# Performance work log

Measured on AMD Instinct MI355X. Metric: run time of the kernel, lower is better.

## Reference

```python
import jax, jax.numpy as jnp
from jax import lax

D_MODEL = 1024
BATCH = 4
SEQ = 8192
DEPTH = 1
DEC_BATCH = 128
DEC_SEQ = 4
PAST_LEN = 16384

MIX_WIDTH = D_MODEL
LRU_WIDTH = MIX_WIDTH // 2
LRU_BLOCKS = 8
LRU_BLOCK_W = LRU_WIDTH // LRU_BLOCKS
LRU_C = 8.0
CONV_W = 4
HEAD_DIM = 64
N_HEADS = (MIX_WIDTH - LRU_WIDTH) // HEAD_DIM
N_KV_HEADS = 2
GROUP = N_HEADS // N_KV_HEADS
ATTN_WIDTH = N_HEADS * HEAD_DIM
KV_WIDTH = N_KV_HEADS * HEAD_DIM
WINDOW = 128
ATTN_BLOCK = WINDOW
ROPE_THETA = 10000.0
D_FF = 2816
NORM_EPS = 1e-6
IN_WIDTH = 2 * LRU_WIDTH + ATTN_WIDTH + 2 * KV_WIDTH
SPLITS = [LRU_WIDTH, 2 * LRU_WIDTH, 2 * LRU_WIDTH + ATTN_WIDTH, 2 * LRU_WIDTH + ATTN_WIDTH + KV_WIDTH]


def rms_norm(x, g):
    xf = x.astype(jnp.float32)
    y = xf * lax.rsqrt(jnp.mean(xf * xf, axis=-1, keepdims=True) + NORM_EPS)
    return (y * g.astype(jnp.float32)).astype(x.dtype)


def swiglu_ffn(x, w_gate, w_up, w_down):
    return (jax.nn.silu(x @ w_gate) * (x @ w_up)) @ w_down


def rope(x, pos):
    half = HEAD_DIM // 2
    inv_freq = ROPE_THETA ** (-jnp.arange(half, dtype=jnp.float32) / half)
    ang = pos.astype(jnp.float32)[:, None] * inv_freq[None, :]
    cos = jnp.cos(ang)[:, None, :]
    sin = jnp.sin(ang)[:, None, :]
    xf = x.astype(jnp.float32)
    x1, x2 = xf[..., :half], xf[..., half:]
    return jnp.concatenate([x1 * cos - x2 * sin, x2 * cos + x1 * sin], axis=-1).astype(x.dtype)


def causal_conv(x, buf, w, b):
    T = x.shape[1]
    xc = jnp.concatenate([buf.astype(x.dtype), x], axis=1)
    y = b
    for j in range(CONV_W):
        y = y + xc[:, j:j + T] * w[j]
    return y, xc[:, xc.shape[1] - (CONV_W - 1):]


def _lin_combine(left, right):
    a1, b1 = left
    a2, b2 = right
    return a1 * a2, a2 * b1 + b2


def rg_lru(x, h0, wa, ba, wx, bx, lam):
    B, T, C = x.shape
    xb = x.reshape(B, T, LRU_BLOCKS, LRU_BLOCK_W)
    r = jax.nn.sigmoid(jnp.einsum('btnc,ncd->btnd', xb, wa).reshape(B, T, C) + ba).astype(jnp.float32)
    i = jax.nn.sigmoid(jnp.einsum('btnc,ncd->btnd', xb, wx).reshape(B, T, C) + bx).astype(jnp.float32)
    log_a = -LRU_C * jax.nn.softplus(-lam.astype(jnp.float32)) * r
    a = jnp.exp(log_a)
    u = jnp.sqrt(-jnp.expm1(2.0 * log_a)) * (i * x.astype(jnp.float32))
    u = u.at[:, 0].add(a[:, 0] * h0.astype(jnp.float32))
    _, h = lax.associative_scan(_lin_combine, (a, u), axis=1)
    return h, h[:, -1]


def sink_attention(q, k, v, mask, sinks):
    s = jnp.einsum('...qkgd,...jkd->...kgqj', q, k, preferred_element_type=jnp.float32) * (HEAD_DIM ** -0.5)
    s = jnp.where(mask[..., None, None, :, :], s, -jnp.inf)
    sk = sinks.astype(jnp.float32).reshape(N_KV_HEADS, GROUP, 1, 1)
    mx = jnp.maximum(jnp.max(s, axis=-1, keepdims=True), sk)
    p = jnp.exp(s - mx)
    p = p / (jnp.sum(p, axis=-1, keepdims=True) + jnp.exp(sk - mx))
    o = jnp.einsum('...kgqj,...jkd->...qkgd', p, v.astype(jnp.float32))
    return o.astype(q.dtype)


def swa_banded(q, k, v, sinks):
    B, S = q.shape[0], q.shape[1]
    nb = S // ATTN_BLOCK
    qb = q.reshape(B, nb, ATTN_BLOCK, N_KV_HEADS, GROUP, HEAD_DIM)

    def band(t):
        cur = t.reshape(B, nb, ATTN_BLOCK, N_KV_HEADS, HEAD_DIM)
        prev = jnp.concatenate([jnp.zeros_like(cur[:, :1]), cur[:, :-1]], axis=1)
        return jnp.concatenate([prev, cur], axis=2)

    kb, vb = band(k), band(v)
    qi = jnp.arange(ATTN_BLOCK)[:, None]
    kj = jnp.arange(2 * ATTN_BLOCK)[None, :]
    d = qi + ATTN_BLOCK - kj
    blk = jnp.arange(nb)[:, None, None]
    mask = (d >= 0) & (d < WINDOW) & ((blk > 0) | (kj >= ATTN_BLOCK))
    o = sink_attention(qb, kb, vb, mask, sinks)
    return o.reshape(B, S, N_HEADS, HEAD_DIM)


def swa_cached(q, k, v, k_cache, v_cache, sinks):
    B, T = q.shape[0], q.shape[1]
    W = k_cache.shape[1]
    kk = jnp.concatenate([k_cache.astype(k.dtype), k], axis=1)
    vv = jnp.concatenate([v_cache.astype(v.dtype), v], axis=1)
    d = (jnp.arange(T)[:, None] + W) - jnp.arange(W + T)[None, :]
    mask = (d >= 0) & (d < WINDOW)
    qg = q.reshape(B, T, N_KV_HEADS, GROUP, HEAD_DIM)
    o = sink_attention(qg, kk, vv, mask, sinks)
    return o.reshape(B, T, N_HEADS, HEAD_DIM), kk[:, T:], vv[:, T:]


def token_mixer(hn, pos, h0, conv_buf, k_cache, v_cache, win, mp):
    (w_in, conv_w, conv_b, wa, ba, wx, bx, lam, qn, kn, sinks, lru_on, attn_on, w_out) = mp
    B, T, _ = hn.shape
    proj = hn @ w_in
    x_lru, gate, q, k, v = jnp.split(proj, SPLITS, axis=-1)
    xc, new_conv = causal_conv(x_lru, conv_buf, conv_w, conv_b)
    h, h_last = rg_lru(xc, h0, wa, ba, wx, bx, lam)
    lru_out = rms_norm((h * jax.nn.gelu(gate.astype(jnp.float32))).astype(hn.dtype), lru_on)
    q = rope(rms_norm(q.reshape(B, T, N_HEADS, HEAD_DIM), qn), pos)
    k = rope(rms_norm(k.reshape(B, T, N_KV_HEADS, HEAD_DIM), kn), pos)
    v = v.reshape(B, T, N_KV_HEADS, HEAD_DIM)
    if k_cache is None:
        o = swa_banded(q, k, v, sinks)
        new_k, new_v = k[:, T - win:], v[:, T - win:]
    else:
        o, new_k, new_v = swa_cached(q, k, v, k_cache, v_cache, sinks)
    attn_out = rms_norm(o.reshape(B, T, ATTN_WIDTH), attn_on)
    y = jnp.concatenate([lru_out, attn_out], axis=-1) @ w_out
    return y, h_last.astype(hn.dtype), new_conv, new_k, new_v


def decoder_layer(x, pos, h0, conv_buf, k_cache, v_cache, win, ffn1, mix, ffn2):
    x = x + 0.5 * swiglu_ffn(rms_norm(x, ffn1[0]), ffn1[1], ffn1[2], ffn1[3])
    y, h_last, new_conv, new_k, new_v = token_mixer(rms_norm(x, mix[0]), pos, h0, conv_buf,
                                                    k_cache, v_cache, win, mix[1:])
    x = x + y
    x = x + 0.5 * swiglu_ffn(rms_norm(x, ffn2[0]), ffn2[1], ffn2[2], ffn2[3])
    return x, h_last, new_conv, new_k, new_v


def setup_inputs(seed: int = 0) -> dict:
    key = jax.random.key(seed)
    ks = jax.random.split(key, 32)
    f32 = jnp.float32
    L = DEPTH
    win = min(WINDOW, PAST_LEN)

    def nrm(k, shape, s):
        return jax.random.normal(k, shape, f32) * s

    def gain(k, shape):
        return 1.0 + 0.01 * jax.random.normal(k, shape, f32)

    u = jax.random.uniform(ks[18], (L, LRU_WIDTH), f32, 0.9, 0.999)
    sg = u ** (1.0 / LRU_C)
    lam = jnp.log(sg) - jnp.log1p(-sg)
    return {
        'x_prompt': nrm(ks[0], (BATCH, SEQ, D_MODEL), 1.0),
        'x_sample': nrm(ks[1], (DEC_BATCH, DEC_SEQ, D_MODEL), 1.0),
        'state_lru_h': nrm(ks[2], (L, DEC_BATCH, LRU_WIDTH), 0.5),
        'state_conv': nrm(ks[3], (L, DEC_BATCH, CONV_W - 1, LRU_WIDTH), 1.0),
        'cache_k': nrm(ks[4], (L, DEC_BATCH, win, N_KV_HEADS, HEAD_DIM), 1.0),
        'cache_v': nrm(ks[5], (L, DEC_BATCH, win, N_KV_HEADS, HEAD_DIM), 1.0),
        'ffn1_norm': gain(ks[6], (L, D_MODEL)),
        'ffn1_w_gate': nrm(ks[7], (L, D_MODEL, D_FF), D_MODEL ** -0.5),
        'ffn1_w_up': nrm(ks[8], (L, D_MODEL, D_FF), D_MODEL ** -0.5),
        'ffn1_w_down': nrm(ks[9], (L, D_FF, D_MODEL), D_FF ** -0.5),
        'mix_norm': gain(ks[10], (L, D_MODEL)),
        'w_in': nrm(ks[11], (L, D_MODEL, IN_WIDTH), D_MODEL ** -0.5),
        'conv_w': nrm(ks[12], (L, CONV_W, LRU_WIDTH), CONV_W ** -0.5),
        'conv_b': nrm(ks[13], (L, LRU_WIDTH), 0.01),
        'lru_wa': nrm(ks[14], (L, LRU_BLOCKS, LRU_BLOCK_W, LRU_BLOCK_W), LRU_BLOCK_W ** -0.5),
        'lru_ba': nrm(ks[15], (L, LRU_WIDTH), 0.01),
        'lru_wx': nrm(ks[16], (L, LRU_BLOCKS, LRU_BLOCK_W, LRU_BLOCK_W), LRU_BLOCK_W ** -0.5),
        'lru_bx': nrm(ks[17], (L, LRU_WIDTH), 0.01),
        'lru_lambda': lam,
        'q_norm': gain(ks[19], (L, HEAD_DIM)),
        'k_norm': gain(ks[20], (L, HEAD_DIM)),
        'attn_sinks': nrm(ks[21], (L, N_HEADS), 0.5),
        'lru_out_norm': gain(ks[22], (L, LRU_WIDTH)),
        'attn_out_norm': gain(ks[23], (L, ATTN_WIDTH)),
        'w_out': nrm(ks[24], (L, MIX_WIDTH, D_MODEL), MIX_WIDTH ** -0.5),
        'ffn2_norm': gain(ks[25], (L, D_MODEL)),
        'ffn2_w_gate': nrm(ks[26], (L, D_MODEL, D_FF), D_MODEL ** -0.5),
        'ffn2_w_up': nrm(ks[27], (L, D_MODEL, D_FF), D_MODEL ** -0.5),
        'ffn2_w_down': nrm(ks[28], (L, D_FF, D_MODEL), D_FF ** -0.5),
    }


def reference(x_prompt, x_sample, state_lru_h, state_conv, cache_k, cache_v,
              ffn1_norm, ffn1_w_gate, ffn1_w_up, ffn1_w_down,
              mix_norm, w_in, conv_w, conv_b, lru_wa, lru_ba, lru_wx, lru_bx, lru_lambda,
              q_norm, k_norm, attn_sinks, lru_out_norm, attn_out_norm, w_out,
              ffn2_norm, ffn2_w_gate, ffn2_w_up, ffn2_w_down):
    win = min(WINDOW, PAST_LEN)
    pos_p = jnp.arange(SEQ, dtype=jnp.int32)
    pos_s = PAST_LEN + jnp.arange(DEC_SEQ, dtype=jnp.int32)
    yp, ys = x_prompt, x_sample
    p_h, p_c, p_k, p_v = [], [], [], []
    s_h, s_c, s_k, s_v = [], [], [], []
    for l in range(DEPTH):
        ffn1 = (ffn1_norm[l], ffn1_w_gate[l], ffn1_w_up[l], ffn1_w_down[l])
        mix = (mix_norm[l], w_in[l], conv_w[l], conv_b[l], lru_wa[l], lru_ba[l], lru_wx[l], lru_bx[l],
               lru_lambda[l], q_norm[l], k_norm[l], attn_sinks[l], lru_out_norm[l], attn_out_norm[l], w_out[l])
        ffn2 = (ffn2_norm[l], ffn2_w_gate[l], ffn2_w_up[l], ffn2_w_down[l])
        h0 = jnp.zeros((BATCH, LRU_WIDTH), x_prompt.dtype)
        c0 = jnp.zeros((BATCH, CONV_W - 1, LRU_WIDTH), x_prompt.dtype)
        yp, h, c, k, v = decoder_layer(yp, pos_p, h0, c0, None, None, win, ffn1, mix, ffn2)
        p_h.append(h); p_c.append(c); p_k.append(k); p_v.append(v)
        ys, h, c, k, v = decoder_layer(ys, pos_s, state_lru_h[l], state_conv[l], cache_k[l], cache_v[l],
                                       win, ffn1, mix, ffn2)
        s_h.append(h); s_c.append(c); s_k.append(k); s_v.append(v)
    prompt_lru_h, prompt_conv = jnp.stack(p_h), jnp.stack(p_c)
    prompt_k, prompt_v = jnp.stack(p_k), jnp.stack(p_v)
    sample_lru_h, sample_conv = jnp.stack(s_h), jnp.stack(s_c)
    sample_k, sample_v = jnp.stack(s_k), jnp.stack(s_v)
    return (yp, ys, prompt_lru_h, prompt_conv, prompt_k, prompt_v, sample_lru_h, sample_conv, sample_k, sample_v)
```

## Files before the change

### kernel.hip

```cpp
#include <hip/hip_runtime.h>
#include <cstdio>
#include <cstdint>
#include <cmath>
namespace pg8 {
#define PG8_LAS __attribute__((address_space(3)))
typedef unsigned short bf16_t;
typedef short bf16x8 __attribute__((ext_vector_type(8)));
typedef float f32x4 __attribute__((ext_vector_type(4)));
typedef unsigned u32x4 __attribute__((ext_vector_type(4)));
constexpr int BM = 256, BK = 64, HALF = 128, HTB = HALF * BK * 2  , STAGE_BYTES = 8 * HTB, NXCD = 8, WGM = 8;

__host__ __device__ __forceinline__ int lds_byte(int r, int c) { const int st = (r >> 4) * 2 + (c >> 5), rr = r & 15, cc = c & 31, ob = rr * 64 + cc * 2; return st * 1024 + (ob ^ (((ob >> 9) & 1) << 5)); }
__host__ __device__ __forceinline__ void stage_rc(int b, int& R, int& C) { const int st = b / 1024, sb = b % 1024, swz = sb ^ (((sb >> 9) & 1) << 5); R = (st >> 1) * 16 + swz / 64; C = (st & 1) * 32 + (swz % 64) / 2; }
__host__ __device__ __forceinline__ int perm32(int rho) { const int n = rho >> 4, i = rho & 15; return 8 * (i >> 2) + 4 * n + (i & 3); }

struct Unit { int pm, pn; };
struct Gemm { const bf16_t* A; const bf16_t* Bt; int M, N, K; };

struct StaticOrder {
    int nM, nN, nwg, G, c;
    __host__ __device__ void init(int M, int N, int G_, int c_) { nM = M / BM; nN = N / BM; nwg = nM * nN; G = G_; c = c_; }
    __host__ __device__ bool next(int i, Unit& u) const {
        const long L = (long)i * G + c; if (L >= nwg) return false;
        int wgid = (int)L; { const int q = nwg / NXCD, r = nwg % NXCD, xcd = wgid % NXCD, off = wgid / NXCD; wgid = (xcd < r ? xcd * (q + 1) : r * (q + 1) + (xcd - r) * q) + off; }
        const int nig = WGM * nN, gid = wgid / nig, fm = gid * WGM, gsz = (nM - fm) < WGM ? (nM - fm) : WGM;
        u.pm = fm + ((wgid % nig) % gsz); u.pn = (wgid % nig) / gsz; return true;
    }
    __device__ __forceinline__ void a_ready(const Unit&) const {}
    __device__ __forceinline__ void done(const Unit&) const {}
};

__device__ __forceinline__ unsigned cvt_pk_bf16(float lo, float hi) { unsigned r; asm volatile("v_cvt_pk_bf16_f32 %0, %1, %2" : "=v"(r) : "v"(lo), "v"(hi)); return r; }
typedef float f32x2 __attribute__((ext_vector_type(2)));
typedef unsigned u32x2 __attribute__((ext_vector_type(2)));
constexpr float RMS_EPS = 1e-6f;
__device__ __forceinline__ float row_rs(const float* ssq, int r) {
    const f32x4* p = (const f32x4*)(ssq + (size_t)r * 16);
    const f32x4 a = p[0], b = p[1], c = p[2], d = p[3];
    const float s = ((a[0] + a[1]) + (a[2] + a[3])) + ((b[0] + b[1]) + (b[2] + b[3])) + ((c[0] + c[1]) + (c[2] + c[3])) + ((d[0] + d[1]) + (d[2] + d[3]));
    return __builtin_amdgcn_rsqf(s * (1.0f / 1024.0f) + RMS_EPS);
}
__device__ __forceinline__ float silu_f(float g) { return g * __builtin_amdgcn_rcpf(1.0f + __builtin_amdgcn_exp2f(g * -1.4426950408889634f)); }

struct EpiSwiglu {
    static constexpr bool PERM = true, AFTER_DRAIN = false;
    bf16_t* H; int ldh; const float* ssq;
    __device__ __forceinline__ void operator()(const f32x4 (&acc)[2][2][4][2], const Unit& u, int wr, int wc, int fr, int fq) const {
        const int row0 = u.pm * BM + wr * 64 + fr, col0 = u.pn * HALF + wc * 32 + 8 * fq;
#pragma unroll
        for (int ai = 0; ai < 2; ++ai)
#pragma unroll
            for (int m = 0; m < 4; ++m) {
                const int r = row0 + ai * HALF + m * 16; const float rs = row_rs(ssq, r);
                float hv[8];
#pragma unroll
                for (int n = 0; n < 2; ++n)
#pragma unroll
                    for (int e = 0; e < 4; ++e) hv[n * 4 + e] = silu_f(acc[ai][0][m][n][e] * rs) * (acc[ai][1][m][n][e] * rs);
                u32x4 w; w.x = cvt_pk_bf16(hv[0], hv[1]); w.y = cvt_pk_bf16(hv[2], hv[3]); w.z = cvt_pk_bf16(hv[4], hv[5]); w.w = cvt_pk_bf16(hv[6], hv[7]);
                *(u32x4*)(H + (size_t)r * ldh + col0) = w;
            }
    }
};
struct EpiScaleBf16 {
    static constexpr bool PERM = true, AFTER_DRAIN = false;
    bf16_t* O; int ldc; const float* ssq;
    __device__ __forceinline__ void operator()(const f32x4 (&acc)[2][2][4][2], const Unit& u, int wr, int wc, int fr, int fq) const {
        const int row0 = u.pm * BM + wr * 64 + fr, col0 = u.pn * BM + wc * 32 + 8 * fq;
#pragma unroll
        for (int ai = 0; ai < 2; ++ai)
#pragma unroll
            for (int m = 0; m < 4; ++m) {
                const int r = row0 + ai * HALF + m * 16; const float rs = row_rs(ssq, r);
#pragma unroll
                for (int bj = 0; bj < 2; ++bj) {
                    const f32x4 v0 = acc[ai][bj][m][0] * rs, v1 = acc[ai][bj][m][1] * rs;
                    u32x4 w; w.x = cvt_pk_bf16(v0[0], v0[1]); w.y = cvt_pk_bf16(v0[2], v0[3]); w.z = cvt_pk_bf16(v1[0], v1[1]); w.w = cvt_pk_bf16(v1[2], v1[3]);
                    *(u32x4*)(O + (size_t)r * ldc + col0 + bj * HALF) = w;
                }
            }
    }
};
template <bool WITH_XB> struct EpiResid {
    static constexpr bool PERM = false, AFTER_DRAIN = false;
    const float* base0; const float* base1; int split; float* out; bf16_t* xb; float* ssq; float scale;
    __device__ __forceinline__ void operator()(const f32x4 (&acc)[2][2][4][2], const Unit& u, int wr, int wc, int fr, int fq) const {
        const int row0 = u.pm * BM + wr * 64 + fr, col0 = u.pn * BM + wc * 32 + 4 * fq;
        const float* bp = (u.pm * BM < split) ? base0 : base1 - (size_t)split * 1024;
#pragma unroll
        for (int ai = 0; ai < 2; ++ai)
#pragma unroll
            for (int m = 0; m < 4; ++m) {
                const int r = row0 + ai * HALF + m * 16; const size_t off = (size_t)r * 1024 + col0; float s = 0.f;
#pragma unroll
                for (int bj = 0; bj < 2; ++bj)
#pragma unroll
                    for (int n = 0; n < 2; ++n) {
                        const f32x4 b = *(const f32x4*)(bp + off + bj * HALF + n * 16);
                        const f32x4 o = b + acc[ai][bj][m][n] * scale;
                        *(f32x4*)(out + off + bj * HALF + n * 16) = o;
                        if (WITH_XB) { s += (o[0] * o[0] + o[1] * o[1]) + (o[2] * o[2] + o[3] * o[3]);
                            u32x2 w; w.x = cvt_pk_bf16(o[0], o[1]); w.y = cvt_pk_bf16(o[2], o[3]); *(u32x2*)(xb + off + bj * HALF + n * 16) = w; }
                    }
                if (WITH_XB) { s += __shfl_xor(s, 16); s += __shfl_xor(s, 32); if (fq == 0) ssq[(size_t)r * 16 + u.pn * 4 + wc] = s; }
            }
    }
};
template <class Epi, class Sched, bool ALIGN_EPI = false, bool SP2 = false>
__device__ __forceinline__ void gemm_phase(PG8_LAS unsigned char* lds, const Gemm g, const Sched& S, const Epi& E) {
    const int tid = threadIdx.x, wid = __builtin_amdgcn_readfirstlane(tid >> 6), lane = tid & 63, wr = wid >> 2, wc = wid & 3, fr = lane & 15, fq = lane >> 4;
    const int K = g.K, nt = K / BK;
    unsigned voffA[2], voffB[2];
#pragma unroll
    for (int i = 0; i < 2; ++i) { int R, C; stage_rc(tid * 16 + i * 8192, R, C); const int Rb = Epi::PERM ? ((R & ~31) + perm32(R & 31)) : R;
        voffA[i] = (unsigned)(R * K + C) * 2u; voffB[i] = (unsigned)(Rb * K + C) * 2u; }
    const size_t kstep = (size_t)(BK * 2);
    const size_t hstep = (size_t)HALF * K * 2;
    const size_t tstep = 2 * hstep;
    const unsigned ldsw = (unsigned)wid * 1024u;
    const int aoff = lds_byte(wr * 64 + fr, fq * 8), boff = lds_byte(wc * 32 + fr, fq * 8);
#define PG8_SA(b, h) (((b) * 2 + (h)) * HTB)
#define PG8_SB(b, h) ((4 + (b) * 2 + (h)) * HTB)
#define PG8_STAGE(bufoff, gbase, voff) do { _Pragma("unroll") for (int _i = 0; _i < 2; ++_i) \
        __builtin_amdgcn_global_load_lds((const unsigned*)((const char*)(gbase) + (voff)[_i]), (PG8_LAS unsigned*)(lds + (bufoff) + ldsw + _i * 8192), 16, 0, 0); } while (0)
#define PG8_LDA(dst, b, h) do { _Pragma("unroll") for (int m = 0; m < 4; ++m) _Pragma("unroll") for (int k = 0; k < 2; ++k) dst[m][k] = *(const PG8_LAS bf16x8*)(lds + PG8_SA(b, h) + aoff + m * 2048 + k * 1024); } while (0)
#define PG8_LDB(dst, b, h) do { _Pragma("unroll") for (int n = 0; n < 2; ++n) _Pragma("unroll") for (int k = 0; k < 2; ++k) dst[n][k] = *(const PG8_LAS bf16x8*)(lds + PG8_SB(b, h) + boff + n * 2048 + k * 1024); } while (0)
#define PG8_MMA(ai, bj, At, Bt) do { __builtin_amdgcn_s_setprio(1); _Pragma("unroll") for (int m = 0; m < 4; ++m) _Pragma("unroll") for (int n = 0; n < 2; ++n) _Pragma("unroll") for (int k = 0; k < 2; ++k) \
        acc[ai][bj][m][n] = __builtin_amdgcn_mfma_f32_16x16x32_bf16(Bt[n][k], At[m][k], acc[ai][bj][m][n], 0, 0, 0); __builtin_amdgcn_s_setprio(0); } while (0)
#define PG8_WAIT_V(n) asm volatile("s_waitcnt vmcnt(" #n ")" ::: "memory")
#define PG8_WAIT_L(n) asm volatile("s_waitcnt lgkmcnt(" #n ")" ::: "memory")
#define PG8_BAR __builtin_amdgcn_s_barrier()
#define PG8_SCHED __builtin_amdgcn_sched_barrier(0)
    Unit cur, nxt; int ui = 0;
    if (!S.next(0, cur)) return;
    f32x4 acc[2][2][4][2];
#pragma unroll
    for (int a = 0; a < 2; ++a)
#pragma unroll
        for (int b = 0; b < 2; ++b)
#pragma unroll
            for (int m = 0; m < 4; ++m)
#pragma unroll
                for (int n = 0; n < 2; ++n) acc[a][b][m][n] = (f32x4){0.f, 0.f, 0.f, 0.f};
    bf16x8 At[4][2], B0[2][2], B1[2][2];
    const char* cA = (const char*)g.A + (size_t)cur.pm * tstep; const char* cB = (const char*)g.Bt + (size_t)cur.pn * tstep;
    S.a_ready(cur);
    if constexpr (SP2) {
        PG8_STAGE(PG8_SB(0, 0), cB, voffB); PG8_STAGE(PG8_SB(0, 1), cB + hstep, voffB); PG8_STAGE(PG8_SA(0, 0), cA, voffA); PG8_STAGE(PG8_SA(0, 1), cA + hstep, voffA);
        if (wr == 1) PG8_BAR;
        PG8_WAIT_V(2); PG8_BAR;
        PG8_STAGE(PG8_SB(1, 0), cB + kstep, voffB); PG8_STAGE(PG8_SA(1, 0), cA + kstep, voffA); PG8_STAGE(PG8_SB(1, 1), cB + hstep + kstep, voffB);
        PG8_WAIT_V(6); PG8_BAR;
    } else {
        PG8_STAGE(PG8_SB(0, 0), cB, voffB); PG8_STAGE(PG8_SA(0, 0), cA, voffA); PG8_STAGE(PG8_SB(0, 1), cB + hstep, voffB); PG8_STAGE(PG8_SA(0, 1), cA + hstep, voffA);
        if (wr == 1) PG8_BAR;
        PG8_WAIT_V(4); PG8_BAR;
        PG8_STAGE(PG8_SB(1, 0), cB + kstep, voffB); PG8_STAGE(PG8_SA(1, 0), cA + kstep, voffA); PG8_STAGE(PG8_SB(1, 1), cB + hstep + kstep, voffB);
        PG8_WAIT_V(6); PG8_BAR;
    }
    for (;;) {
        const bool has_next = S.next(ui + 1, nxt);
        const char* nA = has_next ? (const char*)g.A + (size_t)nxt.pm * tstep : cA; const char* nB = has_next ? (const char*)g.Bt + (size_t)nxt.pn * tstep : cB;
        for (int t = 0; t < nt; t += 2) {
            const bool last = (t == nt - 2);
            const char* a1 = cA + (size_t)(t + 1) * kstep;
            const char* a2 = last ? nA : cA + (size_t)(t + 2) * kstep; const char* b2 = last ? nB : cB + (size_t)(t + 2) * kstep;
            const char* a3 = a2 + kstep; const char* b3 = b2 + kstep;
            if (last && has_next) S.a_ready(nxt);
            if constexpr (SP2) {
            PG8_LDB(B0, 0, 0); PG8_LDB(B1, 0, 1); PG8_SCHED; PG8_LDA(At, 0, 0); PG8_STAGE(PG8_SA(1, 1), a1 + hstep, voffA);
            PG8_WAIT_V(8); PG8_WAIT_L(0); PG8_BAR; PG8_MMA(0, 0, At, B0); PG8_MMA(0, 1, At, B1); PG8_BAR; PG8_SCHED;
            PG8_LDA(At, 0, 1); PG8_STAGE(PG8_SB(0, 0), b2, voffB); PG8_STAGE(PG8_SB(0, 1), b2 + hstep, voffB); PG8_STAGE(PG8_SA(0, 0), a2, voffA);
            PG8_WAIT_V(8); PG8_WAIT_L(0); PG8_BAR; PG8_MMA(1, 0, At, B0); PG8_MMA(1, 1, At, B1); PG8_BAR; PG8_SCHED;
            PG8_LDB(B0, 1, 0); PG8_LDB(B1, 1, 1); PG8_SCHED; PG8_LDA(At, 1, 0); PG8_STAGE(PG8_SA(0, 1), a2 + hstep, voffA);
            PG8_WAIT_V(8); PG8_WAIT_L(0); PG8_BAR; PG8_MMA(0, 0, At, B0); PG8_MMA(0, 1, At, B1); PG8_BAR; PG8_SCHED;
            PG8_LDA(At, 1, 1); PG8_STAGE(PG8_SB(1, 0), b3, voffB); PG8_STAGE(PG8_SB(1, 1), b3 + hstep, voffB); PG8_STAGE(PG8_SA(1, 0), a3, voffA);
            PG8_WAIT_V(8); PG8_WAIT_L(0); PG8_BAR; PG8_MMA(1, 0, At, B0); PG8_MMA(1, 1, At, B1); PG8_BAR; PG8_SCHED;
            } else {
            PG8_LDB(B0, 0, 0); PG8_SCHED; PG8_LDA(At, 0, 0); PG8_STAGE(PG8_SA(1, 1), a1 + hstep, voffA);
            PG8_WAIT_L(8); PG8_BAR; PG8_WAIT_L(0); PG8_MMA(0, 0, At, B0); PG8_BAR; PG8_SCHED;
            PG8_LDB(B1, 0, 1); PG8_STAGE(PG8_SB(0, 0), b2, voffB);
            PG8_BAR; PG8_WAIT_L(0); PG8_MMA(0, 1, At, B1); PG8_BAR;
            PG8_LDA(At, 0, 1); PG8_STAGE(PG8_SA(0, 0), a2, voffA);
            PG8_BAR; PG8_WAIT_L(0); PG8_MMA(1, 0, At, B0); PG8_BAR; PG8_SCHED;
            PG8_STAGE(PG8_SB(0, 1), b2 + hstep, voffB);
            PG8_WAIT_V(6); PG8_BAR; PG8_MMA(1, 1, At, B1); PG8_BAR;
            PG8_LDB(B0, 1, 0); PG8_SCHED; PG8_LDA(At, 1, 0); PG8_STAGE(PG8_SA(0, 1), a2 + hstep, voffA);
            PG8_WAIT_L(8); PG8_BAR; PG8_WAIT_L(0); PG8_MMA(0, 0, At, B0); PG8_BAR; PG8_SCHED;
            PG8_LDB(B1, 1, 1); PG8_STAGE(PG8_SB(1, 0), b3, voffB);
            PG8_BAR; PG8_WAIT_L(0); PG8_MMA(0, 1, At, B1); PG8_BAR;
            PG8_LDA(At, 1, 1); PG8_STAGE(PG8_SA(1, 0), a3, voffA);
            PG8_BAR; PG8_WAIT_L(0); PG8_MMA(1, 0, At, B0); PG8_BAR; PG8_SCHED;
            PG8_STAGE(PG8_SB(1, 1), b3 + hstep, voffB);
            PG8_WAIT_V(6); PG8_BAR; PG8_MMA(1, 1, At, B1); PG8_BAR;
            }
        }
        if constexpr (ALIGN_EPI) { if (wr == 0) PG8_BAR; }
        if constexpr (!Epi::AFTER_DRAIN) { E(acc, cur, wr, wc, fr, fq); S.done(cur); }
        if (!has_next) break;
#pragma unroll
        for (int a = 0; a < 2; ++a)
#pragma unroll
            for (int b = 0; b < 2; ++b)
#pragma unroll
                for (int m = 0; m < 4; ++m)
#pragma unroll
                    for (int n = 0; n < 2; ++n) acc[a][b][m][n] = (f32x4){0.f, 0.f, 0.f, 0.f};
        cur = nxt; cA = nA; cB = nB; ++ui;
        if constexpr (ALIGN_EPI) { if (wr == 1) PG8_BAR; }
    }
    PG8_WAIT_V(0);
    if constexpr (!ALIGN_EPI) { if (wr == 0) PG8_BAR; }
    PG8_BAR;
    if constexpr (Epi::AFTER_DRAIN) { E.fused(acc, cur, wr, wc, fr, fq, lds, wid, lane); S.done(cur); }
#undef PG8_SA
#undef PG8_SB
#undef PG8_STAGE
#undef PG8_LDA
#undef PG8_LDB
#undef PG8_MMA
#undef PG8_WAIT_V
#undef PG8_WAIT_L
#undef PG8_BAR
#undef PG8_SCHED
}
}

constexpr int NWAVES = 8;
constexpr int DM = 1024, BATCH = 4, SEQ = 8192, MP = BATCH * SEQ, DEC_B = 128, DEC_T = 4, MS = DEC_B * DEC_T, MT = MP + MS;
constexpr int LRU_W = 512, NH = 8, NKV = 2, HD = 64, DFF = 2816, INW = 1792, WIN = 128, PAST = 16384;
constexpr int C_XL = 0, C_GATE = 512, C_Q = 1024, C_K = 1536, C_V = 1664;
constexpr int NCHUNK = 64, CHUNK = SEQ / NCHUNK;
constexpr float EPS = 1e-6f, LOG2E = 1.4426950408889634f;
constexpr size_t O_YP = 0, O_YS = 33554432, O_PH = 34078720, O_PC = 34080768, O_PK = 34086912, O_PV = 34152448, O_SH = 34217984, O_SC = 34283520, O_SK = 34480128, O_SV = 36577280, O_END = 38674432;
constexpr size_t MiB = 1u << 20;
constexpr size_t WS_CTL = 0, CTL_ZERO_BYTES = 1 * MiB;
constexpr size_t WS_WGU1 = 2 * MiB, WS_WD1 = 13 * MiB, WS_WIN = 19 * MiB, WS_WOUT = 23 * MiB, WS_WGU2 = 25 * MiB, WS_WD2 = 36 * MiB;
constexpr size_t WS_ROPE = 42 * MiB;
constexpr size_t WS_SSQ = 45 * MiB;
constexpr size_t WS_LSUM = 48 * MiB;
constexpr size_t WS_XB = 50 * MiB;
constexpr size_t WS_CAT = 115 * MiB;
constexpr size_t WS_PROJ = 180 * MiB;
constexpr size_t WS_H = 294 * MiB;
constexpr size_t WS_END = 473 * MiB;
constexpr int ROPE_ROWS = SEQ + DEC_T;
constexpr int CW_TMO = 0, CW_BAR = 4096;
constexpr int RING_OFF = 0, RING_BYTES = 131072;
constexpr int SCR_BYTES = 147456;
constexpr int LDSCTL_OFF = SCR_BYTES, MISC_OFF = LDSCTL_OFF + 64;
constexpr int LDS_BYTES = SCR_BYTES + 512;
// ... 455 lines not shown
            const float cc = F.ROPEC[(size_t)(SEQ + t) * 32 + i], sv = F.ROPES[(size_t)(SEQ + t) * 32 + i];
            const float o1 = x1 * cc - x2 * sv, o2 = x2 * cc + x1 * sv;
            Kc[(WIN + t) * SK_ROW + kvh * SK_KVH + i] = o1; Kc[(WIN + t) * SK_ROW + kvh * SK_KVH + 32 + i] = o2;
            const float v1 = bf1(pr[C_V + kvh * 64 + i]), v2 = bf1(pr[C_V + kvh * 64 + 32 + i]);
            Vc[(WIN + t) * 128 + kvh * 64 + i] = v1; Vc[(WIN + t) * 128 + kvh * 64 + 32 + i] = v2;
            const size_t oo = ((size_t)(WIN - DEC_T + t) * NKV + kvh) * HD;
            ok[oo + i] = o1; ok[oo + 32 + i] = o2; ov[oo + i] = v1; ov[oo + 32 + i] = v2;
        }
    }
    __syncthreads();
    const int head = w, kvh = w >> 2;
    const float sinkl2 = F.in[I_SINK][head] * LOG2E;
    float osave[4];
#pragma unroll
    for (int t = 0; t < DEC_T; ++t) {
        {
            const float x = bf1(F.PROJ[(row0 + t) * INW + C_Q + head * 64 + lane]);
            const float ss = wave_sum(x * x);
            const float xn = x * __builtin_amdgcn_rsqf(ss * (1.0f / 64.0f) + EPS) * F.in[I_QN][lane];
            const float other = __shfl_xor(xn, 32);
            const int i = lane & 31; const float cc = F.ROPEC[(size_t)(SEQ + t) * 32 + i], sv = F.ROPES[(size_t)(SEQ + t) * 32 + i];
            const float qo = (lane < 32) ? (xn * cc - other * sv) : (xn * cc + other * sv);
            qs[w * 64 + lane] = qo * (0.125f * LOG2E);
        }
        LDS_WAIT(); asm volatile("" ::: "memory");
        const int j0 = t + 1 + lane, j1 = j0 + 64;
        float s0 = 0.f, s1 = 0.f;
        const LAS f32x4* q4 = (const LAS f32x4*)(qs + w * 64);
        const LAS f32x4* k0 = (const LAS f32x4*)(Kc + j0 * SK_ROW + kvh * SK_KVH); const LAS f32x4* k1 = (const LAS f32x4*)(Kc + j1 * SK_ROW + kvh * SK_KVH);
#pragma unroll
        for (int d4 = 0; d4 < 16; ++d4) { const f32x4 q = q4[d4], a = k0[d4], c = k1[d4];
            s0 += q[0] * a[0] + q[1] * a[1] + q[2] * a[2] + q[3] * a[3]; s1 += q[0] * c[0] + q[1] * c[1] + q[2] * c[2] + q[3] * c[3]; }
        float mx = wave_max(fmaxf(s0, s1)); mx = fmaxf(mx, sinkl2);
        const float p0 = __builtin_amdgcn_exp2f(s0 - mx), p1 = __builtin_amdgcn_exp2f(s1 - mx);
        const float l = wave_sum(p0 + p1) + __builtin_amdgcn_exp2f(sinkl2 - mx);
        float o = 0.f;
        for (int jj = 0; jj < 64; ++jj) {
            const float pa = __shfl(p0, jj), pb = __shfl(p1, jj);
            o += pa * Vc[(t + 1 + jj) * 128 + kvh * 64 + lane] + pb * Vc[(t + 65 + jj) * 128 + kvh * 64 + lane];
        }
        o *= __builtin_amdgcn_rcpf(l);
        osave[t] = o;
        const float hq = wave_sum(o * o); if (lane == 0) hs[t * 8 + w] = hq;
    }
    __syncthreads();
#pragma unroll
    for (int t = 0; t < DEC_T; ++t) { float s = 0.f;
#pragma unroll
        for (int w2 = 0; w2 < 8; ++w2) s += hs[t * 8 + w2];
        F.CAT[(row0 + t) * DM + 512 + head * 64 + lane] = (bf16)f2bf(osave[t] * __builtin_amdgcn_rsqf(s * (1.0f / 512.0f) + EPS) * F.in[I_AON][head * 64 + lane]); }
    __syncthreads();
}

#ifndef MK_N_LAUNCHES
#define MK_N_LAUNCHES 1
#endif
constexpr int N_PHASES = 9;
constexpr int N_LAUNCHES = MK_N_LAUNCHES;
struct Args { const float* in[29]; float* out; unsigned char* ws; int ph_lo, ph_hi, li, pad; };
__global__ void __launch_bounds__(NWAVES * 64, 2) hymba_fwd(Args args) {
    extern __shared__ __attribute__((aligned(16))) unsigned char lds[];
    Frame F;
    F.lds = (LAS unsigned char*)lds;
    F.MISC = (volatile LAS unsigned*)(F.lds + MISC_OFF);
    F.tid = threadIdx.x; F.lane = F.tid & 63; F.wave = __builtin_amdgcn_readfirstlane(F.tid >> 6);
    F.G = gridDim.x; { const int bx = blockIdx.x; F.vcu = (F.G % 8 == 0) ? (bx % 8) * (F.G / 8) + bx / 8 : bx; }
    unsigned char* ws = args.ws;
    F.ctl = (gu32*)(ws + WS_CTL);
#pragma unroll
    for (int i = 0; i < 29; ++i) F.in[i] = args.in[i];
    F.out = args.out;
    F.WGU1 = (bf16*)(ws + WS_WGU1); F.WD1 = (bf16*)(ws + WS_WD1); F.WINT = (bf16*)(ws + WS_WIN); F.WOUT = (bf16*)(ws + WS_WOUT); F.WGU2 = (bf16*)(ws + WS_WGU2); F.WD2 = (bf16*)(ws + WS_WD2);
    F.ROPEC = (float*)(ws + WS_ROPE); F.ROPES = F.ROPEC + ROPE_ROWS * 32; F.SSQ = (float*)(ws + WS_SSQ); F.LSUM = (float*)(ws + WS_LSUM);
    F.XB = (bf16*)(ws + WS_XB); F.CAT = (bf16*)(ws + WS_CAT); F.PROJ = (bf16*)(ws + WS_PROJ); F.HB = (bf16*)(ws + WS_H);
    for (int u = F.tid; u < (LDS_BYTES - LDSCTL_OFF) / 4; u += NWAVES * 64) ((LAS unsigned*)(F.lds + LDSCTL_OFF))[u] = 0u;
    __syncthreads();
    XcdBarrier bar; bar.bar = (unsigned*)(F.ctl + CW_BAR); bar.x = 0; bar.st = nullptr;
    if (N_LAUNCHES == 1) bar = xcd_barrier_post((unsigned*)(F.ctl + CW_BAR), F.MISC + 8);
#define GRID_BAR() do { if (N_LAUNCHES == 1) xcd_barrier(bar); } while (0)
    const int lo = args.ph_lo, hi = args.ph_hi;
#define IN(k) (lo <= (k) && (k) < hi)
#define BOTH(k) (IN(k) && IN((k) + 1))

#ifndef SKIP_P0
    if (IN(0)) { p0_prologue(F); if (BOTH(0)) GRID_BAR(); }
#endif
    if (IN(1)) {
        pg8::Gemm g{F.XB, F.WGU1, MT, 2 * DFF, DM}; pg8::StaticOrder S; S.init(MT, 2 * DFF, F.G, (int)blockIdx.x);
        pg8::EpiSwiglu E{F.HB, DFF, F.SSQ};
        pg8::gemm_phase<pg8::EpiSwiglu, pg8::StaticOrder, true, true>(F.lds + RING_OFF, g, S, E);
        if (BOTH(1)) GRID_BAR();
    }
    if (IN(2)) {
        pg8::Gemm g{F.HB, F.WD1, MT, DM, DFF}; pg8::StaticOrder S; S.init(MT, DM, F.G, (int)blockIdx.x);
        pg8::EpiResid<true> E{F.in[I_XP], F.in[I_XS], MP, F.out, F.XB, F.SSQ, 0.5f};
        pg8::gemm_phase<pg8::EpiResid<true>, pg8::StaticOrder, true, true>(F.lds + RING_OFF, g, S, E);
        if (BOTH(2)) GRID_BAR();
    }
    if (IN(3)) {
        pg8::Gemm g{F.XB, F.WINT, MT, INW, DM}; pg8::StaticOrder S; S.init(MT, INW, F.G, (int)blockIdx.x);
        pg8::EpiScaleBf16 E{F.PROJ, INW, F.SSQ};
        pg8::gemm_phase<pg8::EpiScaleBf16, pg8::StaticOrder, true, true>(F.lds + RING_OFF, g, S, E);
        if (BOTH(3)) GRID_BAR();
    }
    if (IN(4)) {
#ifndef SKIP_ATTN
        for (int it = blockIdx.x; it < BATCH * (SEQ / WIN); it += F.G) attn_prompt_item(F, it);
#endif
#ifndef SKIP_LRU1
        for (int it = blockIdx.x; it < BATCH * NCHUNK; it += F.G) lru_prompt_item<1>(F, it);
#endif
#ifndef SKIP_SAMPLE
        for (int it = blockIdx.x; it < DEC_B; it += F.G) sample_item(F, it);
#endif
        if (BOTH(4)) GRID_BAR();
    }
    if (IN(5)) {
#ifndef SKIP_LRU2
        for (int it = blockIdx.x; it < BATCH * NCHUNK; it += F.G) lru_prompt_item<2>(F, it);
#endif
        if (BOTH(5)) GRID_BAR();
    }
    if (IN(6)) {
        pg8::Gemm g{F.CAT, F.WOUT, MT, DM, DM}; pg8::StaticOrder S; S.init(MT, DM, F.G, (int)blockIdx.x);
        pg8::EpiResid<true> E{F.out, F.out, MT, F.out, F.XB, F.SSQ, 1.0f};
        pg8::gemm_phase<pg8::EpiResid<true>, pg8::StaticOrder, true, true>(F.lds + RING_OFF, g, S, E);
        if (BOTH(6)) GRID_BAR();
    }
    if (IN(7)) {
        pg8::Gemm g{F.XB, F.WGU2, MT, 2 * DFF, DM}; pg8::StaticOrder S; S.init(MT, 2 * DFF, F.G, (int)blockIdx.x);
        pg8::EpiSwiglu E{F.HB, DFF, F.SSQ};
        pg8::gemm_phase<pg8::EpiSwiglu, pg8::StaticOrder, true, true>(F.lds + RING_OFF, g, S, E);
        if (BOTH(7)) GRID_BAR();
    }
    if (IN(8)) {
        pg8::Gemm g{F.HB, F.WD2, MT, DM, DFF}; pg8::StaticOrder S; S.init(MT, DM, F.G, (int)blockIdx.x);
        pg8::EpiResid<false> E{F.out, F.out, MT, F.out, nullptr, nullptr, 0.5f};
        pg8::gemm_phase<pg8::EpiResid<false>, pg8::StaticOrder, true, true>(F.lds + RING_OFF, g, S, E);
    }
#undef IN
#undef BOTH
}

extern "C" void kernel_launch(void* const* d_in, const int* in_sizes, int n_in, void* d_out, int out_size, void* d_ws, size_t ws_size, hipStream_t stream) {
    static int grid = 0;
    if (grid == 0) {
        if (n_in != 29 || in_sizes[0] != MP * DM || (size_t)out_size != O_END || ws_size < WS_END) { fprintf(stderr, "kernel_launch: unexpected shapes (n_in %d in0 %d out %d ws %zu); nothing launched\n", n_in, n_in > 0 ? in_sizes[0] : -1, out_size, ws_size); grid = -1; return; }
        int dev = 0, cus = 0, per_cu = 0;
        if (hipGetDevice(&dev) != hipSuccess || hipDeviceGetAttribute(&cus, hipDeviceAttributeMultiprocessorCount, dev) != hipSuccess) { fprintf(stderr, "kernel_launch: device query failed\n"); grid = -1; return; }
        if (hipFuncSetAttribute((const void*)hymba_fwd, hipFuncAttributeMaxDynamicSharedMemorySize, LDS_BYTES) != hipSuccess) { fprintf(stderr, "kernel_launch: hipFuncSetAttribute failed\n"); grid = -1; return; }
        if (hipOccupancyMaxActiveBlocksPerMultiprocessor(&per_cu, (const void*)hymba_fwd, NWAVES * 64, LDS_BYTES) != hipSuccess || per_cu < 1) { fprintf(stderr, "kernel_launch: occupancy query reports %d workgroups per CU\n", per_cu); per_cu = 1; }
        (void)hipGetLastError();
        grid = cus;
    }
    if (grid < 0) return;
    if (hipMemsetAsync((char*)d_ws + WS_CTL, 0, CTL_ZERO_BYTES, stream) != hipSuccess) { fprintf(stderr, "kernel_launch: memset failed\n"); return; }
    Args a{};
    for (int i = 0; i < 29; ++i) a.in[i] = (const float*)d_in[i];
    a.out = (float*)d_out; a.ws = (unsigned char*)d_ws;
    if (N_LAUNCHES == 1) {
        a.ph_lo = 0; a.ph_hi = N_PHASES; a.li = 0;
        hipLaunchKernelGGL(hymba_fwd, dim3(grid), dim3(NWAVES * 64), LDS_BYTES, stream, a);
    } else {
        for (int li = 0; li < N_PHASES; ++li) { a.ph_lo = li; a.ph_hi = li + 1; a.li = li; hipLaunchKernelGGL(hymba_fwd, dim3(grid), dim3(NWAVES * 64), LDS_BYTES, stream, a); }
    }
    const hipError_t le = hipPeekAtLastError();
    if (le != hipSuccess) fprintf(stderr, "kernel_launch: launch failed: %s\n", hipGetErrorName(le));
}
```

Before: 1.946 ms.

## Split decode rows into small split-K GEMM and keep residual in bf16

```diff
diff --git a/kernel.hip b/kernel.hip
--- a/kernel.hip
+++ b/kernel.hip
@@ -42,16 +42,23 @@
 }
 __device__ __forceinline__ float silu_f(float g) { return g * __builtin_amdgcn_rcpf(1.0f + __builtin_amdgcn_exp2f(g * -1.4426950408889634f)); }
 
+constexpr int RS_CACHE_OFF = STAGE_BYTES;
+template <class Sched> __device__ __forceinline__ void rs_cache_fill(PG8_LAS unsigned char* lds, const Sched& S, const float* ssq) {
+    PG8_LAS float* rsl = (PG8_LAS float*)(lds + RS_CACHE_OFF); Unit u; const int t = threadIdx.x & 255, hf = threadIdx.x >> 8;
+    for (int i = hf; S.next(i, u); i += 2) rsl[i * 256 + t] = row_rs(ssq, u.pm * BM + t);
+    __syncthreads();
+}
 struct EpiSwiglu {
     static constexpr bool PERM = true, AFTER_DRAIN = false;
-    bf16_t* H; int ldh; const float* ssq;
-    __device__ __forceinline__ void operator()(const f32x4 (&acc)[2][2][4][2], const Unit& u, int wr, int wc, int fr, int fq) const {
+    bf16_t* H; int ldh;
+    __device__ __forceinline__ void operator()(const f32x4 (&acc)[2][2][4][2], const Unit& u, int wr, int wc, int fr, int fq, int ui, PG8_LAS unsigned char* lds) const {
         const int row0 = u.pm * BM + wr * 64 + fr, col0 = u.pn * HALF + wc * 32 + 8 * fq;
+        const PG8_LAS float* rsl = (const PG8_LAS float*)(lds + RS_CACHE_OFF) + ui * 256 + wr * 64 + fr;
 #pragma unroll
         for (int ai = 0; ai < 2; ++ai)
 #pragma unroll
             for (int m = 0; m < 4; ++m) {
-                const int r = row0 + ai * HALF + m * 16; const float rs = row_rs(ssq, r);
+                const int r = row0 + ai * HALF + m * 16; const float rs = rsl[ai * HALF + m * 16];
                 float hv[8];
 #pragma unroll
                 for (int n = 0; n < 2; ++n)
@@ -64,14 +71,15 @@
 };
 struct EpiScaleBf16 {
     static constexpr bool PERM = true, AFTER_DRAIN = false;
-    bf16_t* O; int ldc; const float* ssq;
-    __device__ __forceinline__ void operator()(const f32x4 (&acc)[2][2][4][2], const Unit& u, int wr, int wc, int fr, int fq) const {
+    bf16_t* O; int ldc;
+    __device__ __forceinline__ void operator()(const f32x4 (&acc)[2][2][4][2], const Unit& u, int wr, int wc, int fr, int fq, int ui, PG8_LAS unsigned char* lds) const {
         const int row0 = u.pm * BM + wr * 64 + fr, col0 = u.pn * BM + wc * 32 + 8 * fq;
+        const PG8_LAS float* rsl = (const PG8_LAS float*)(lds + RS_CACHE_OFF) + ui * 256 + wr * 64 + fr;
 #pragma unroll
         for (int ai = 0; ai < 2; ++ai)
 #pragma unroll
             for (int m = 0; m < 4; ++m) {
-                const int r = row0 + ai * HALF + m * 16; const float rs = row_rs(ssq, r);
+                const int r = row0 + ai * HALF + m * 16; const float rs = rsl[ai * HALF + m * 16];
 #pragma unroll
                 for (int bj = 0; bj < 2; ++bj) {
                     const f32x4 v0 = acc[ai][bj][m][0] * rs, v1 = acc[ai][bj][m][1] * rs;
@@ -81,29 +89,37 @@
             }
     }
 };
-template <bool WITH_XB> struct EpiResid {
+__device__ __forceinline__ f32x4 bf4_to_f32(u32x2 w) { f32x4 r; r[0] = __builtin_bit_cast(float, w.x << 16); r[1] = __builtin_bit_cast(float, w.x & 0xffff0000u); r[2] = __builtin_bit_cast(float, w.y << 16); r[3] = __builtin_bit_cast(float, w.y & 0xffff0000u); return r; }
+template <int MODE> struct EpiResid {
     static constexpr bool PERM = false, AFTER_DRAIN = false;
-    const float* base0; const float* base1; int split; float* out; bf16_t* xb; float* ssq; float scale;
-    __device__ __forceinline__ void operator()(const f32x4 (&acc)[2][2][4][2], const Unit& u, int wr, int wc, int fr, int fq) const {
+    const float* basef; float* out; bf16_t* xb; float* ssq; float scale;
+    __device__ __forceinline__ void operator()(const f32x4 (&acc)[2][2][4][2], const Unit& u, int wr, int wc, int fr, int fq, int ui, PG8_LAS unsigned char* lds) const {
         const int row0 = u.pm * BM + wr * 64 + fr, col0 = u.pn * BM + wc * 32 + 4 * fq;
-        const float* bp = (u.pm * BM < split) ? base0 : base1 - (size_t)split * 1024;
-#pragma unroll
-        for (int ai = 0; ai < 2; ++ai)
-#pragma unroll
-            for (int m = 0; m < 4; ++m) {
-                const int r = row0 + ai * HALF + m * 16; const size_t off = (size_t)r * 1024 + col0; float s = 0.f;
+#pragma unroll
+        for (int ai = 0; ai < 2; ++ai) {
+            f32x4 pre[4][2][2];
+#pragma unroll
+            for (int m = 0; m < 4; ++m) { const size_t off = (size_t)(row0 + ai * HALF + m * 16) * 1024 + col0;
 #pragma unroll
                 for (int bj = 0; bj < 2; ++bj)
 #pragma unroll
                     for (int n = 0; n < 2; ++n) {
-                        const f32x4 b = *(const f32x4*)(bp + off + bj * HALF + n * 16);
-                        const f32x4 o = b + acc[ai][bj][m][n] * scale;
-                        *(f32x4*)(out + off + bj * HALF + n * 16) = o;
-                        if (WITH_XB) { s += (o[0] * o[0] + o[1] * o[1]) + (o[2] * o[2] + o[3] * o[3]);
+                        if (MODE == 0) pre[m][bj][n] = *(const f32x4*)(basef + off + bj * HALF + n * 16);
+                        else pre[m][bj][n] = bf4_to_f32(*(const u32x2*)(xb + off + bj * HALF + n * 16)); } }
+#pragma unroll
+            for (int m = 0; m < 4; ++m) { const int r = row0 + ai * HALF + m * 16; const size_t off = (size_t)r * 1024 + col0; float s = 0.f;
+#pragma unroll
+                for (int bj = 0; bj < 2; ++bj)
+#pragma unroll
+                    for (int n = 0; n < 2; ++n) {
+                        const f32x4 o = pre[m][bj][n] + acc[ai][bj][m][n] * scale;
+                        if (MODE == 2) *(f32x4*)(out + off + bj * HALF + n * 16) = o;
+                        else { s += (o[0] * o[0] + o[1] * o[1]) + (o[2] * o[2] + o[3] * o[3]);
                             u32x2 w; w.x = cvt_pk_bf16(o[0], o[1]); w.y = cvt_pk_bf16(o[2], o[3]); *(u32x2*)(xb + off + bj * HALF + n * 16) = w; }
                     }
-                if (WITH_XB) { s += __shfl_xor(s, 16); s += __shfl_xor(s, 32); if (fq == 0) ssq[(size_t)r * 16 + u.pn * 4 + wc] = s; }
+                if (MODE != 2) { s += __shfl_xor(s, 16); s += __shfl_xor(s, 32); if (fq == 0) ssq[(size_t)r * 16 + u.pn * 4 + wc] = s; }
             }
+        }
     }
 };
 template <class Epi, class Sched, bool ALIGN_EPI = false, bool SP2 = false>
@@ -196,7 +212,7 @@
             }
         }
         if constexpr (ALIGN_EPI) { if (wr == 0) PG8_BAR; }
-        if constexpr (!Epi::AFTER_DRAIN) { E(acc, cur, wr, wc, fr, fq); S.done(cur); }
+        if constexpr (!Epi::AFTER_DRAIN) { E(acc, cur, wr, wc, fr, fq, ui, lds); S.done(cur); }
         if (!has_next) break;
 #pragma unroll
         for (int a = 0; a < 2; ++a)
@@ -758,6 +774,86 @@
     __syncthreads();
 }
 
+struct SEpiSwiglu {
+    bf16* H; const float* ssq;
+    __device__ __forceinline__ int brow0(int cb) const { const int hc0 = 32 * cb; return (hc0 >> 7) * 256 + (hc0 & 127); }
+    __device__ __forceinline__ int brow1(int cb) const { return brow0(cb) + 128; }
+    __device__ __forceinline__ void operator()(const f32x16& a0, const f32x16& a1, int r, int cb, int h) const {
+        const float rs = pg8::row_rs(ssq, r);
+#pragma unroll
+        for (int g = 0; g < 4; ++g) { float hv[4];
+#pragma unroll
+            for (int e = 0; e < 4; ++e) hv[e] = pg8::silu_f(a0[4 * g + e] * rs) * (a1[4 * g + e] * rs);
+            v2u w; w.x = cvtpk(hv[0], hv[1]); w.y = cvtpk(hv[2], hv[3]); *(v2u*)(H + (size_t)r * DFF + 32 * cb + 8 * g + 4 * h) = w; }
+    }
+};
+struct SEpiScale {
+    bf16* O; int ldc; const float* ssq;
+    __device__ __forceinline__ int brow0(int cb) const { return 64 * cb; }
+    __device__ __forceinline__ int brow1(int cb) const { return 64 * cb + 32; }
+    __device__ __forceinline__ void operator()(const f32x16& a0, const f32x16& a1, int r, int cb, int h) const {
+        const float rs = pg8::row_rs(ssq, r);
+#pragma unroll
+        for (int g = 0; g < 4; ++g) {
+            v2u w; w.x = cvtpk(a0[4 * g] * rs, a0[4 * g + 1] * rs); w.y = cvtpk(a0[4 * g + 2] * rs, a0[4 * g + 3] * rs); *(v2u*)(O + (size_t)r * ldc + 64 * cb + 8 * g + 4 * h) = w;
+            v2u x; x.x = cvtpk(a1[4 * g] * rs, a1[4 * g + 1] * rs); x.y = cvtpk(a1[4 * g + 2] * rs, a1[4 * g + 3] * rs); *(v2u*)(O + (size_t)r * ldc + 64 * cb + 32 + 8 * g + 4 * h) = x; }
+    }
+};
+template <int MODE> struct SEpiResid {
+    const float* basef; float* out; bf16* xb; float* ssq; float scale;
+    __device__ __forceinline__ int brow0(int cb) const { return 64 * cb; }
+    __device__ __forceinline__ int brow1(int cb) const { return 64 * cb + 32; }
+    __device__ __forceinline__ void operator()(const f32x16& a0, const f32x16& a1, int r, int cb, int h) const {
+        float s = 0.f;
+#pragma unroll
+        for (int a = 0; a < 2; ++a)
+#pragma unroll
+            for (int g = 0; g < 4; ++g) { const size_t off = (size_t)r * DM + 64 * cb + 32 * a + 8 * g + 4 * h;
+                f32x4 b; if (MODE == 0) b = *(const f32x4*)(basef + off); else b = pg8::bf4_to_f32(*(const v2u*)(xb + off));
+                const f32x4 v = a == 0 ? (f32x4){a0[4 * g], a0[4 * g + 1], a0[4 * g + 2], a0[4 * g + 3]} : (f32x4){a1[4 * g], a1[4 * g + 1], a1[4 * g + 2], a1[4 * g + 3]};
+                const f32x4 o = b + v * scale;
+                if (MODE == 2) *(f32x4*)(out + off) = o;
+                else { s += (o[0] * o[0] + o[1] * o[1]) + (o[2] * o[2] + o[3] * o[3]); v2u w; w.x = cvtpk(o[0], o[1]); w.y = cvtpk(o[2], o[3]); *(v2u*)(xb + off) = w; } }
+        if (MODE != 2) { s += __shfl_xor(s, 32); if (h == 0) ssq[(size_t)r * 16 + cb] = s; }
+    }
+};
+template <int K, int KS, class Epi> __device__ __forceinline__ void small_gemm(Frame& F, const bf16* A, int lda, const bf16* Bt, int ncb, const Epi& E) {
+    int lane_ = F.lane; asm volatile("" : "+v"(lane_));
+    const int lane = lane_, w = F.wave, ql = lane & 31, h = lane >> 5;
+    const int nitems = 16 * ncb * KS;
+    LAS float* red = (LAS float*)F.lds;
+    for (int base = blockIdx.x * NWAVES; base < nitems; base += F.G * NWAVES) {
+        const int it = base + w; const bool valid = it < nitems;
+        const int tile = it / KS, ks = it % KS, rb = tile & 15, cb = tile >> 4;
+        f32x16 acc0 = {0.f, 0.f, 0.f, 0.f, 0.f, 0.f, 0.f, 0.f, 0.f, 0.f, 0.f, 0.f, 0.f, 0.f, 0.f, 0.f}, acc1 = acc0;
+        const int r = MP + 32 * rb + ql;
+        if (valid) {
+            const bf16* ap = A + (size_t)r * lda + ks * (K / KS) + 8 * h;
+            const bf16* b0 = Bt + (size_t)(E.brow0(cb) + ql) * K + ks * (K / KS) + 8 * h;
+            const bf16* b1 = Bt + (size_t)(E.brow1(cb) + ql) * K + ks * (K / KS) + 8 * h;
+#pragma unroll 8
+            for (int k0 = 0; k0 < K / KS; k0 += 16) {
+                const bf16x8 af = *(const bf16x8*)(ap + k0), bf0 = *(const bf16x8*)(b0 + k0), bf1v = *(const bf16x8*)(b1 + k0);
+                acc0 = __builtin_amdgcn_mfma_f32_32x32x16_bf16(bf0, af, acc0, 0, 0, 0);
+                acc1 = __builtin_amdgcn_mfma_f32_32x32x16_bf16(bf1v, af, acc1, 0, 0, 0);
+            }
+        }
+        if (KS > 1) {
+#pragma unroll
+            for (int q = 0; q < 16; ++q) { red[((w * 2 + 0) * 16 + q) * 64 + lane] = acc0[q]; red[((w * 2 + 1) * 16 + q) * 64 + lane] = acc1[q]; }
+            __syncthreads();
+            if (valid && ks == 0) {
+#pragma unroll
+                for (int j = 1; j < KS; ++j)
+#pragma unroll
+                    for (int q = 0; q < 16; ++q) { acc0[q] += red[(((w + j) * 2 + 0) * 16 + q) * 64 + lane]; acc1[q] += red[(((w + j) * 2 + 1) * 16 + q) * 64 + lane]; }
+            }
+        }
+        if (valid && ks == 0) E(acc0, acc1, r, cb, h);
+        if (KS > 1) __syncthreads();
+    }
+}
+
 #ifndef MK_N_LAUNCHES
 #define MK_N_LAUNCHES 1
 #endif
@@ -787,29 +883,36 @@
     const int lo = args.ph_lo, hi = args.ph_hi;
 #define IN(k) (lo <= (k) && (k) < hi)
 #define BOTH(k) (IN(k) && IN((k) + 1))
+#ifndef PROBE_REP
+#define PROBE_REP 0
+#endif
+#define REP(k) for (int rep_ = 0; rep_ < (((PROBE_REP >> (k)) & 1) ? 2 : 1); ++rep_)
 
 #ifndef SKIP_P0
-    if (IN(0)) { p0_prologue(F); if (BOTH(0)) GRID_BAR(); }
+    if (IN(0)) REP(0) { p0_prologue(F); if (BOTH(0)) GRID_BAR(); }
 #endif
-    if (IN(1)) {
-        pg8::Gemm g{F.XB, F.WGU1, MT, 2 * DFF, DM}; pg8::StaticOrder S; S.init(MT, 2 * DFF, F.G, (int)blockIdx.x);
-        pg8::EpiSwiglu E{F.HB, DFF, F.SSQ};
+    if (IN(1)) REP(1) {
+        pg8::Gemm g{F.XB, F.WGU1, MP, 2 * DFF, DM}; pg8::StaticOrder S; S.init(MP, 2 * DFF, F.G, (int)blockIdx.x);
+        pg8::EpiSwiglu E{F.HB, DFF}; pg8::rs_cache_fill(F.lds + RING_OFF, S, F.SSQ);
         pg8::gemm_phase<pg8::EpiSwiglu, pg8::StaticOrder, true, true>(F.lds + RING_OFF, g, S, E);
+        { SEpiSwiglu SE{F.HB, F.SSQ}; small_gemm<DM, 1, SEpiSwiglu>(F, F.XB, DM, F.WGU1, DFF / 32, SE); }
         if (BOTH(1)) GRID_BAR();
     }
-    if (IN(2)) {
-        pg8::Gemm g{F.HB, F.WD1, MT, DM, DFF}; pg8::StaticOrder S; S.init(MT, DM, F.G, (int)blockIdx.x);
-        pg8::EpiResid<true> E{F.in[I_XP], F.in[I_XS], MP, F.out, F.XB, F.SSQ, 0.5f};
-        pg8::gemm_phase<pg8::EpiResid<true>, pg8::StaticOrder, true, true>(F.lds + RING_OFF, g, S, E);
+    if (IN(2)) REP(2) {
+        pg8::Gemm g{F.HB, F.WD1, MP, DM, DFF}; pg8::StaticOrder S; S.init(MP, DM, F.G, (int)blockIdx.x);
+        pg8::EpiResid<0> E{F.in[I_XP], nullptr, F.XB, F.SSQ, 0.5f};
+        pg8::gemm_phase<pg8::EpiResid<0>, pg8::StaticOrder, true, true>(F.lds + RING_OFF, g, S, E);
+        { SEpiResid<0> SE{F.in[I_XS] - (size_t)MP * DM, nullptr, F.XB, F.SSQ, 0.5f}; small_gemm<DFF, 8, SEpiResid<0>>(F, F.HB, DFF, F.WD1, DM / 64, SE); }
         if (BOTH(2)) GRID_BAR();
     }
-    if (IN(3)) {
-        pg8::Gemm g{F.XB, F.WINT, MT, INW, DM}; pg8::StaticOrder S; S.init(MT, INW, F.G, (int)blockIdx.x);
-        pg8::EpiScaleBf16 E{F.PROJ, INW, F.SSQ};
+    if (IN(3)) REP(3) {
+        pg8::Gemm g{F.XB, F.WINT, MP, INW, DM}; pg8::StaticOrder S; S.init(MP, INW, F.G, (int)blockIdx.x);
+        pg8::EpiScaleBf16 E{F.PROJ, INW}; pg8::rs_cache_fill(F.lds + RING_OFF, S, F.SSQ);
         pg8::gemm_phase<pg8::EpiScaleBf16, pg8::StaticOrder, true, true>(F.lds + RING_OFF, g, S, E);
+        { SEpiScale SE{F.PROJ, INW, F.SSQ}; small_gemm<DM, 4, SEpiScale>(F, F.XB, DM, F.WINT, INW / 64, SE); }
         if (BOTH(3)) GRID_BAR();
     }
-    if (IN(4)) {
+    if (IN(4)) REP(4) {
 #ifndef SKIP_ATTN
         for (int it = blockIdx.x; it < BATCH * (SEQ / WIN); it += F.G) attn_prompt_item(F, it);
 #endif
@@ -821,28 +924,31 @@
 #endif
         if (BOTH(4)) GRID_BAR();
     }
-    if (IN(5)) {
+    if (IN(5)) REP(5) {
 #ifndef SKIP_LRU2
         for (int it = blockIdx.x; it < BATCH * NCHUNK; it += F.G) lru_prompt_item<2>(F, it);
 #endif
         if (BOTH(5)) GRID_BAR();
     }
     if (IN(6)) {
-        pg8::Gemm g{F.CAT, F.WOUT, MT, DM, DM}; pg8::StaticOrder S; S.init(MT, DM, F.G, (int)blockIdx.x);
-        pg8::EpiResid<true> E{F.out, F.out, MT, F.out, F.XB, F.SSQ, 1.0f};
-        pg8::gemm_phase<pg8::EpiResid<true>, pg8::StaticOrder, true, true>(F.lds + RING_OFF, g, S, E);
+        pg8::Gemm g{F.CAT, F.WOUT, MP, DM, DM}; pg8::StaticOrder S; S.init(MP, DM, F.G, (int)blockIdx.x);
+        pg8::EpiResid<1> E{nullptr, nullptr, F.XB, F.SSQ, 1.0f};
+        pg8::gemm_phase<pg8::EpiResid<1>, pg8::StaticOrder, true, true>(F.lds + RING_OFF, g, S, E);
+        { SEpiResid<1> SE{nullptr, nullptr, F.XB, F.SSQ, 1.0f}; small_gemm<DM, 8, SEpiResid<1>>(F, F.CAT, DM, F.WOUT, DM / 64, SE); }
         if (BOTH(6)) GRID_BAR();
     }
-    if (IN(7)) {
-        pg8::Gemm g{F.XB, F.WGU2, MT, 2 * DFF, DM}; pg8::StaticOrder S; S.init(MT, 2 * DFF, F.G, (int)blockIdx.x);
-        pg8::EpiSwiglu E{F.HB, DFF, F.SSQ};
+    if (IN(7)) REP(7) {
+        pg8::Gemm g{F.XB, F.WGU2, MP, 2 * DFF, DM}; pg8::StaticOrder S; S.init(MP, 2 * DFF, F.G, (int)blockIdx.x);
+        pg8::EpiSwiglu E{F.HB, DFF}; pg8::rs_cache_fill(F.lds + RING_OFF, S, F.SSQ);
         pg8::gemm_phase<pg8::EpiSwiglu, pg8::StaticOrder, true, true>(F.lds + RING_OFF, g, S, E);
+        { SEpiSwiglu SE{F.HB, F.SSQ}; small_gemm<DM, 1, SEpiSwiglu>(F, F.XB, DM, F.WGU2, DFF / 32, SE); }
         if (BOTH(7)) GRID_BAR();
     }
     if (IN(8)) {
-        pg8::Gemm g{F.HB, F.WD2, MT, DM, DFF}; pg8::StaticOrder S; S.init(MT, DM, F.G, (int)blockIdx.x);
-        pg8::EpiResid<false> E{F.out, F.out, MT, F.out, nullptr, nullptr, 0.5f};
-        pg8::gemm_phase<pg8::EpiResid<false>, pg8::StaticOrder, true, true>(F.lds + RING_OFF, g, S, E);
+        pg8::Gemm g{F.HB, F.WD2, MP, DM, DFF}; pg8::StaticOrder S; S.init(MP, DM, F.G, (int)blockIdx.x);
+        pg8::EpiResid<2> E{nullptr, F.out, F.XB, nullptr, 0.5f};
+        pg8::gemm_phase<pg8::EpiResid<2>, pg8::StaticOrder, true, true>(F.lds + RING_OFF, g, S, E);
+        { SEpiResid<2> SE{nullptr, F.out, F.XB, nullptr, 0.5f}; small_gemm<DFF, 8, SEpiResid<2>>(F, F.HB, DFF, F.WD2, DM / 64, SE); }
     }
 #undef IN
 #undef BOTH
```

Result: faster. 1.733 ms (-10.9%).
